# Kernel tuning notes

Hardware: AMD Instinct MI355X
Metric: run time of the kernel (lower is better)

Reference implementation:

```python
import math
import jax, jax.numpy as jnp
from jax import lax
import numpy as np

D_MODEL = 1024
BATCH = 1
SEQ = 16384
DEPTH = 1

EPS = 1e-6
SSM_WIDTH = 512
SSM_GROUP = 16
SSM_GROUPS = SSM_WIDTH // SSM_GROUP
SSM_STATE = 64
DT_MIN = 1e-3
DT_MAX = 1e-1
NSA_HEADS = 8
NSA_KV_HEADS = 2
GQA_RATIO = NSA_HEADS // NSA_KV_HEADS
HEAD_DIM = 64
NSA_WIDTH = NSA_HEADS * HEAD_DIM
KV_WIDTH = NSA_KV_HEADS * HEAD_DIM
CMP_LEN = 32
CMP_STRIDE = 16
CMP_HIDDEN = 256
SLC_LEN = 64
N_SEL = 16
N_LOCAL = 2
WINDOW = 512
Q_BLOCK = 128
BIG = 1e4
REL_BUCKETS = 32
REL_MAX_DIST = 128
D_FF = -(-8 * D_MODEL // (3 * 256)) * 256

IN_SIZES = [SSM_WIDTH, NSA_WIDTH] + [KV_WIDTH] * 6 + [3 * NSA_HEADS, 2 * D_MODEL]
IN_COLS = sum(IN_SIZES)
IN_SPLITS = [int(v) for v in np.cumsum(IN_SIZES)[:-1]]


def rmsnorm(x, g):
    x32 = x.astype(jnp.float32)
    y = x32 * lax.rsqrt(jnp.mean(x32 * x32, axis=-1, keepdims=True) + EPS)
    return (y * g.astype(jnp.float32)).astype(x.dtype)


def masked_softmax(logits, mask):
    l = jnp.where(mask, logits.astype(jnp.float32), -1e30)
    m = jnp.max(l, axis=-1, keepdims=True)
    p = jnp.exp(l - m) * mask
    return p / jnp.maximum(jnp.sum(p, axis=-1, keepdims=True), 1e-30)


def t5_bucket(dist):
    n = jnp.maximum(dist, 0)
    max_exact = REL_BUCKETS // 2
    nf = jnp.maximum(n, 1).astype(jnp.float32)
    large = max_exact + (jnp.log(nf / max_exact) / math.log(REL_MAX_DIST / max_exact)
                         * (REL_BUCKETS - max_exact)).astype(jnp.int32)
    large = jnp.minimum(large, REL_BUCKETS - 1)
    return jnp.where(n < max_exact, n, large)


def head_bias(rel_bias, dist):
    b = rel_bias.astype(jnp.float32)[t5_bucket(dist)]
    b = b.reshape(dist.shape + (NSA_KV_HEADS, GQA_RATIO))
    return jnp.transpose(b, (2, 3, 0, 1))


def s5_mixer(u, a_re, a_im, log_dt, b_re, b_im, c_re, c_im, d, w_glu):
    bsz, s, _ = u.shape
    f32 = jnp.float32
    lam = lax.complex(a_re.astype(f32), a_im.astype(f32))
    dt = jnp.exp(log_dt.astype(f32))[:, None]
    lam_bar = jnp.exp(lam * dt)
    b = lax.complex(b_re.astype(f32), b_im.astype(f32))
    b_bar = ((lam_bar - 1.0) / lam)[..., None] * b
    c = lax.complex(c_re.astype(f32), c_im.astype(f32))
    ug = u.astype(f32).reshape(bsz, s, SSM_GROUPS, SSM_GROUP)
    bu = jnp.einsum("bsgc,gpc->bsgp", ug.astype(jnp.complex64), b_bar)
    a = jnp.broadcast_to(lam_bar, bu.shape)

    def combine(e1, e2):
        a1, x1 = e1
        a2, x2 = e2
        return a1 * a2, a2 * x1 + x2

    _, states = lax.associative_scan(combine, (a, bu), axis=1)
    y = jnp.einsum("bsgp,gcp->bsgc", states, c).real \
        + d.astype(f32).reshape(SSM_GROUPS, SSM_GROUP) * ug
    y = y.reshape(bsz, s, SSM_WIDTH).astype(u.dtype)
    z = jax.nn.gelu(y)
    return z * jax.nn.sigmoid(z @ w_glu)


def compress(k, pos, w1, w2):
    bsz, s = k.shape[0], k.shape[1]
    n_cmp = (s - CMP_LEN) // CMP_STRIDE + 1
    idx = np.arange(n_cmp)[:, None] * CMP_STRIDE + np.arange(CMP_LEN)[None, :]
    blocks = k[:, idx] + pos[None, None, :, None, :]
    blocks = jnp.transpose(blocks, (0, 1, 3, 2, 4)).reshape(bsz, n_cmp, NSA_KV_HEADS, CMP_LEN * HEAD_DIM)
    return jax.nn.gelu(blocks @ w1) @ w2


def nsa_mixer(q, kc, vc, ks, vs, kw, vw, gates, rel_bias):
    bsz, s = q.shape[0], q.shape[1]
    n_cmp = kc.shape[1]
    n_slc = s // SLC_LEN
    n_sel = min(N_SEL, n_slc)
    n_qblk = s // Q_BLOCK
    cmp_end = jnp.asarray(np.arange(n_cmp) * CMP_STRIDE + CMP_LEN - 1, dtype=jnp.int32)
    ratio = SLC_LEN // CMP_STRIDE
    front = CMP_LEN // CMP_STRIDE - 1
    w_ov = [float(v) for v in np.convolve(np.ones(ratio), np.ones(CMP_LEN // CMP_STRIDE))]
    back = ratio * n_slc + len(w_ov) - 1 - front - n_cmp
    ks_t = jnp.transpose(ks.reshape(bsz, n_slc, SLC_LEN, NSA_KV_HEADS, HEAD_DIM), (0, 3, 1, 2, 4))
    vs_t = jnp.transpose(vs.reshape(bsz, n_slc, SLC_LEN, NSA_KV_HEADS, HEAD_DIM), (0, 3, 1, 2, 4))
    pad_w = ((0, 0), (WINDOW, 0), (0, 0), (0, 0))
    kw_pad = jnp.pad(kw, pad_w)
    vw_pad = jnp.pad(vw, pad_w)
    tab_t = rel_bias.astype(jnp.float32).T.reshape(NSA_KV_HEADS, GQA_RATIO, REL_BUCKETS)
    bi = jnp.arange(bsz).reshape(bsz, 1, 1, 1)
    gi = jnp.arange(NSA_KV_HEADS).reshape(1, NSA_KV_HEADS, 1, 1)
    gi6 = jnp.arange(NSA_KV_HEADS).reshape(1, NSA_KV_HEADS, 1, 1, 1, 1)
    ri6 = jnp.arange(GQA_RATIO).reshape(1, 1, GQA_RATIO, 1, 1, 1)
    blk = jnp.arange(n_slc)

    def block(i):
        s0 = i * Q_BLOCK
        t = s0 + jnp.arange(Q_BLOCK)
        qb = lax.dynamic_slice_in_dim(q, s0, Q_BLOCK, axis=1)
        gb = lax.dynamic_slice_in_dim(gates, s0, Q_BLOCK, axis=1)
        dist_c = t[:, None] - cmp_end[None, :]
        logit_c = jnp.einsum("bqgrd,bngd->bgrqn", qb, kc) + head_bias(rel_bias, dist_c)
        p_c = masked_softmax(logit_c, dist_c >= 0)
        o_c = jnp.einsum("bgrqn,bngd->bqgrd", p_c.astype(vc.dtype), vc)
        imp = jnp.pad(p_c.sum(axis=2), ((0, 0), (0, 0), (0, 0), (front, back)))
        p_slc = sum(w_ov[o] * imp[..., o:o + ratio * n_slc:ratio] for o in range(len(w_ov)))
        cur = t // SLC_LEN
        valid = blk[None, :] <= cur[:, None]
        forced = valid & ((blk[None, :] == 0) | (blk[None, :] >= cur[:, None] - (N_LOCAL - 1)))
        score = jnp.where(forced, BIG, jnp.where(valid, p_slc, -BIG))
        _, sel = lax.top_k(score, n_sel)
        ks_g = ks_t[bi, gi, sel]
        vs_g = vs_t[bi, gi, sel]
        pos_s = sel[..., None] * SLC_LEN + jnp.arange(SLC_LEN)
        dist_s = t[None, None, :, None, None] - pos_s
        bias_s = tab_t[gi6, ri6, t5_bucket(dist_s)[:, :, None]]
        logit_s = jnp.einsum("bqgrd,bgqksd->bgrqks", qb, ks_g) + bias_s
        kflat = n_sel * SLC_LEN
        p_s = masked_softmax(logit_s.reshape(bsz, NSA_KV_HEADS, GQA_RATIO, Q_BLOCK, kflat),
                             (dist_s >= 0).reshape(bsz, NSA_KV_HEADS, 1, Q_BLOCK, kflat))
        o_s = jnp.einsum("bgrqk,bgqkd->bqgrd", p_s.astype(vs.dtype),
                         vs_g.reshape(bsz, NSA_KV_HEADS, Q_BLOCK, kflat, HEAD_DIM))
        kwb = lax.dynamic_slice_in_dim(kw_pad, s0, WINDOW + Q_BLOCK, axis=1)
        vwb = lax.dynamic_slice_in_dim(vw_pad, s0, WINDOW + Q_BLOCK, axis=1)
        pos_w = s0 - WINDOW + jnp.arange(WINDOW + Q_BLOCK)
        dist_w = t[:, None] - pos_w[None, :]
        mask_w = (dist_w >= 0) & (dist_w < WINDOW) & (pos_w[None, :] >= 0)
        logit_w = jnp.einsum("bqgrd,bkgd->bgrqk", qb, kwb) + head_bias(rel_bias, dist_w)
        p_w = masked_softmax(logit_w, mask_w)
        o_w = jnp.einsum("bgrqk,bkgd->bqgrd", p_w.astype(vw.dtype), vwb)
        o = gb[..., 0:1] * o_c + gb[..., 1:2] * o_s + gb[..., 2:3] * o_w
        return o.reshape(bsz, Q_BLOCK, NSA_WIDTH)

    out = lax.map(block, jnp.arange(n_qblk))
    return jnp.transpose(out, (1, 0, 2, 3)).reshape(bsz, s, NSA_WIDTH)


def setup_inputs(seed: int = 0) -> dict:
    key = jax.random.key(seed)
    ks = jax.random.split(key, 32)
    nrm = lambda k, shape, scale: jax.random.normal(k, shape, jnp.float32) * scale
    L = DEPTH
    n_idx = jnp.arange(SSM_STATE, dtype=jnp.float32)
    return {
        "x": nrm(ks[0], (BATCH, SEQ, D_MODEL), 1.0),
        "norm_mix_g": 1.0 + nrm(ks[1], (L, D_MODEL), 0.01),
        "w_in": nrm(ks[2], (L, D_MODEL, IN_COLS), D_MODEL ** -0.5),
        "ssm_a_re": -0.5 + nrm(ks[3], (L, SSM_GROUPS, SSM_STATE), 0.01),
        "ssm_a_im": math.pi * n_idx + nrm(ks[4], (L, SSM_GROUPS, SSM_STATE), 0.01),
        "ssm_log_dt": jax.random.uniform(ks[5], (L, SSM_GROUPS), jnp.float32,
                                         math.log(DT_MIN), math.log(DT_MAX)),
        "ssm_b_re": nrm(ks[6], (L, SSM_GROUPS, SSM_STATE, SSM_GROUP), (2 * SSM_GROUP) ** -0.5),
        "ssm_b_im": nrm(ks[7], (L, SSM_GROUPS, SSM_STATE, SSM_GROUP), (2 * SSM_GROUP) ** -0.5),
        "ssm_c_re": nrm(ks[8], (L, SSM_GROUPS, SSM_GROUP, SSM_STATE), SSM_STATE ** -0.5),
        "ssm_c_im": nrm(ks[9], (L, SSM_GROUPS, SSM_GROUP, SSM_STATE), SSM_STATE ** -0.5),
        "ssm_d": nrm(ks[10], (L, SSM_WIDTH), 1.0),
        "ssm_w_glu": nrm(ks[11], (L, SSM_WIDTH, SSM_WIDTH), SSM_WIDTH ** -0.5),
        "w_up_ssm": nrm(ks[12], (L, SSM_WIDTH, D_MODEL), SSM_WIDTH ** -0.5),
        "cmp_pos_k": nrm(ks[13], (L, CMP_LEN, HEAD_DIM), 0.1),
        "cmp_pos_v": nrm(ks[14], (L, CMP_LEN, HEAD_DIM), 0.1),
        "cmp_w1_k": nrm(ks[15], (L, CMP_LEN * HEAD_DIM, CMP_HIDDEN), (CMP_LEN * HEAD_DIM) ** -0.5),
        "cmp_w2_k": nrm(ks[16], (L, CMP_HIDDEN, HEAD_DIM), CMP_HIDDEN ** -0.5),
        "cmp_w1_v": nrm(ks[17], (L, CMP_LEN * HEAD_DIM, CMP_HIDDEN), (CMP_LEN * HEAD_DIM) ** -0.5),
        "cmp_w2_v": nrm(ks[18], (L, CMP_HIDDEN, HEAD_DIM), CMP_HIDDEN ** -0.5),
        "rel_bias": nrm(ks[19], (REL_BUCKETS, NSA_HEADS), 0.5),
        "w_up_nsa": nrm(ks[20], (L, NSA_WIDTH, D_MODEL), NSA_WIDTH ** -0.5),
        "w_out": nrm(ks[21], (L, D_MODEL, D_MODEL), D_MODEL ** -0.5),
        "norm_ffn_g": 1.0 + nrm(ks[22], (L, D_MODEL), 0.01),
        "w_ffn_gate": nrm(ks[23], (L, D_MODEL, D_FF), D_MODEL ** -0.5),
        "w_ffn_up": nrm(ks[24], (L, D_MODEL, D_FF), D_MODEL ** -0.5),
        "w_ffn_down": nrm(ks[25], (L, D_FF, D_MODEL), D_FF ** -0.5),
        "norm_final_g": 1.0 + nrm(ks[26], (D_MODEL,), 0.01),
    }


def reference(x, norm_mix_g, w_in, ssm_a_re, ssm_a_im, ssm_log_dt, ssm_b_re, ssm_b_im,
              ssm_c_re, ssm_c_im, ssm_d, ssm_w_glu, w_up_ssm, cmp_pos_k, cmp_pos_v,
              cmp_w1_k, cmp_w2_k, cmp_w1_v, cmp_w2_v, rel_bias, w_up_nsa, w_out,
              norm_ffn_g, w_ffn_gate, w_ffn_up, w_ffn_down, norm_final_g):
    bsz, s, _ = x.shape
    kv_shape = (bsz, s, NSA_KV_HEADS, HEAD_DIM)
    for l in range(DEPTH):
        h = rmsnorm(x, norm_mix_g[l])
# ... rest of the reference not shown
```

## Files before the change

kernel.hip:

```cpp
#include <hip/hip_runtime.h>
#include <hip/hip_cooperative_groups.h>
#include <cstdio>
#include <cstdint>
namespace cg = cooperative_groups;

#ifndef MK_N_LAUNCHES
#define MK_N_LAUNCHES 1
#endif

namespace pg8 {
#define PG8_LAS __attribute__((address_space(3)))
typedef unsigned short bf16_t;
typedef short bf16x8 __attribute__((ext_vector_type(8)));
typedef float f32x4 __attribute__((ext_vector_type(4)));
typedef unsigned u32x4 __attribute__((ext_vector_type(4)));
constexpr int BM = 256, BK = 64, HALF = 128, HTB = HALF * BK * 2, STAGE_BYTES = 8 * HTB, NXCD = 8, WGM = 8;

__host__ __device__ __forceinline__ int lds_byte(int r, int c) { const int st = (r >> 4) * 2 + (c >> 5), rr = r & 15, cc = c & 31, ob = rr * 64 + cc * 2; return st * 1024 + (ob ^ (((ob >> 9) & 1) << 5)); }
__host__ __device__ __forceinline__ void stage_rc(int b, int& R, int& C) { const int st = b / 1024, sb = b % 1024, swz = sb ^ (((sb >> 9) & 1) << 5); R = (st >> 1) * 16 + swz / 64; C = (st & 1) * 32 + (swz % 64) / 2; }
__host__ __device__ __forceinline__ int perm32(int rho) { const int n = rho >> 4, i = rho & 15; return 8 * (i >> 2) + 4 * n + (i & 3); }

struct Unit { int pm, pn, ks, seg; };
struct Gemm { const bf16_t* A; const bf16_t* Bt; int M, N, K, ld; const bf16_t* A2; const bf16_t* Bt2; };

// ... 583 lines not shown
__device__ __forceinline__ float max16(const f32x16& a) {
    const float m0 = fmaxf(fmaxf(a[0], a[1]), fmaxf(a[2], a[3])), m1 = fmaxf(fmaxf(a[4], a[5]), fmaxf(a[6], a[7])), m2 = fmaxf(fmaxf(a[8], a[9]), fmaxf(a[10], a[11])), m3 = fmaxf(fmaxf(a[12], a[13]), fmaxf(a[14], a[15]));
    return fmaxf(fmaxf(m0, m1), fmaxf(m2, m3)); }
__device__ __forceinline__ float sum16(const f32x16& a) {
    const float s0 = (a[0] + a[1]) + (a[2] + a[3]), s1 = (a[4] + a[5]) + (a[6] + a[7]), s2 = (a[8] + a[9]) + (a[10] + a[11]), s3 = (a[12] + a[13]) + (a[14] + a[15]);
    return (s0 + s1) + (s2 + s3); }
__device__ __forceinline__ int fenc(float f) { int k = __float_as_int(f); return k ^ ((k >> 31) & 0x7fffffff); }
__device__ __forceinline__ float fdec(int k) { return __int_as_float(k ^ ((k >> 31) & 0x7fffffff)); }
#define MFMA32(a, b, c) __builtin_amdgcn_mfma_f32_32x32x16_bf16((a), (b), (c), 0, 0, 0)
#define MFMA16(a, b, c) __builtin_amdgcn_mfma_f32_16x16x32_bf16((a), (b), (c), 0, 0, 0)
#define DPPI(x, ctrl) __builtin_amdgcn_update_dpp(0, (x), (ctrl), 0xF, 0xF, false)

struct AttnPtrs { const bf16* Q; const bf16* KCB; const bf16x8* VTC; const bf16* KW; const bf16x8* VTW; const bf16* KS; const bf16x8* VTS; const bf16* GN; bf16* O; };

__device__ __forceinline__ void attn_stageA(const AttnPtrs& P, int lane, int wave, int tile0, int g, LAS unsigned char* lds) {
    const int hi = lane >> 5, c32 = lane & 31, ti = c32 >> 2, hr = c32 & 3, h = g * 4 + hr, t0 = tile0 + 8 * wave, t = t0 + ti;
    LAS float* scores = (LAS float*)(lds + AT_SC) + (8 * wave) * SCS; const LAS float* BT = (const LAS float*)(lds + AT_BT); LAS int* sel = (LAS int*)(lds + AT_SEL) + (8 * wave) * 16;
    for (int k = lane; k < 8 * SCS / 4; k += 64) ((LAS f32x4*)scores)[k] = (f32x4){0.f, 0.f, 0.f, 0.f};
    bf16x8 bq[4];
#pragma unroll
    for (int ks = 0; ks < 4; ++ks) bq[ks] = *(const bf16x8*)(P.Q + (size_t)t * 512 + h * 64 + 16 * ks + 8 * hi);
    const float cb = BT[hr * 256 + 64];
    const float g0 = bf2f(P.GN[(size_t)t * 32 + h * 3 + 0]), g2 = bf2f(P.GN[(size_t)t * 32 + h * 3 + 2]);
    {   LAS float* XR = (LAS float*)(lds + AT_LIST);
        for (int i = wave * 64 + lane; i < 4 * XRN; i += NWAVES * 64) { const int hh = i / XRN, d = 575 - (i - hh * XRN); XR[i] = (d < 0 || d >= 512) ? -1e30f : BT[hh * 256 + 191 - min(d, 127)]; } }
    LDS_WAIT();
    const int tid = wave * 64 + lane; LAS unsigned char* tb = lds + AT_TILE;
    const int ldrow = tid >> 3, ldch = tid & 7; const unsigned stoff = (tid < 256) ? (unsigned)(ldrow * 128 + ((ldch ^ (ldrow & 7)) << 4)) : (unsigned)(8192 + (tid - 256) * 16);
    const unsigned kof = (unsigned)(c32 * 128), ksw = (unsigned)(c32 & 7);
#define KFRAG(buf, ks) (*(const LAS bf16x8*)(tb + (buf) * 4096 + kof + ((((ks) * 2 + hi) ^ ksw) << 4)))
#define VFRAG(buf, f) (*(const LAS bf16x8*)(tb + 8192 + (buf) * 4096 + ((f) * 64 + lane) * 16))
#define STAGE_LOAD(Kp, kmax, VTp, gmax, n0v) ((tid < 256) ? *(const v4u*)((Kp) + (size_t)min((n0v) + ldrow, (kmax)) * 64 + ldch * 8) : *(const v4u*)((VTp) + (size_t)min((n0v) >> 5, (gmax)) * 256 + (tid - 256)))
#define STAGE_WRITE(v, buf) (*(LAS v4u*)(tb + (buf) * 4096 + stoff) = (v))
#define PVACC(o0v, o1v, buf, a) do { const bf16x8 p0_ = pack8(a[0], a[1], a[2], a[3], a[4], a[5], a[6], a[7]), p1_ = pack8(a[8], a[9], a[10], a[11], a[12], a[13], a[14], a[15]); \
        o0v = MFMA32(VFRAG(buf, 0), p0_, o0v); o0v = MFMA32(VFRAG(buf, 1), p1_, o0v); o1v = MFMA32(VFRAG(buf, 2), p0_, o1v); o1v = MFMA32(VFRAG(buf, 3), p1_, o1v); } while (0)
    constexpr float SM_THR = 8.0f;
#define REF_EVENT(a, mref, started, d, fs) { const float tm_ = xmax32(max16(a)); const bool need_ = started ? (tm_ > SM_THR) : (tm_ > -1e29f); d = 0.f; fs = 1.f; \
        if (__any(need_)) { d = need_ ? tm_ : 0.f; fs = (need_ && started) ? __builtin_amdgcn_exp2f(-d) : 1.f; mref += d; started = started || need_; _Pragma("unroll") for (int r = 0; r < 16; ++r) a[r] -= d; } }
    const int ncb = (tile0 + 63 >= 31) ? min((tile0 + 63 - 31) / 16 + 1, NCMP) : 0, ntc = (ncb + 31) >> 5;
    const int nfar = (t0 >= 144) ? (t0 - 144) / 16 + 1 : 0;
#define CSCORE(a, buf, n0v, farv, refv) do { { const float ini_ = ((farv) ? cb : 0.f) - (refv); _Pragma("unroll") for (int r = 0; r < 16; ++r) a[r] = ini_; } \
        _Pragma("unroll") for (int ks = 0; ks < 4; ++ks) a = MFMA32(KFRAG(buf, ks), bq[ks], a); \
        if (!(farv)) { _Pragma("unroll") for (int r = 0; r < 16; ++r) { const int dist = t - (16 * ((n0v) + crow(r, hi)) + 31); a[r] += BT[hr * 256 + 191 - max(min(dist, 127), -1)]; } } } while (0)
#define STAGE_PROLOGUE(Kp, kmax, VTp, gmax, nbase, ntl) v4u RA, RB; { RA = STAGE_LOAD(Kp, kmax, VTp, gmax, nbase); STAGE_WRITE(RA, 0); RB = STAGE_LOAD(Kp, kmax, VTp, gmax, (nbase) + 32 * min(1, (ntl) - 1)); __syncthreads(); }
    float mc = 0.f, lc = 0.f; bool stc = false;
    if (ntc > 0) {
        STAGE_PROLOGUE(P.KCB, 1023, P.VTC, 31, 0, ntc)
#define C1STEP(iv, BUF, RL, RW) { const int i = (iv); if (i >= ntc) break; const int n0 = 32 * i; RL = STAGE_LOAD(P.KCB, 1023, P.VTC, 31, 32 * min(i + 2, ntc - 1)); \
            const bool far = (n0 + 32 <= nfar); f32x16 a; CSCORE(a, BUF, n0, far, mc); \
            float d_, fs_; REF_EVENT(a, mc, stc, d_, fs_) lc *= fs_; \
            _Pragma("unroll") for (int r = 0; r < 16; ++r) a[r] = __builtin_amdgcn_exp2f(a[r]); \
            lc += xsum32(sum16(a)); STAGE_WRITE(RW, (BUF) ^ 1); __syncthreads(); }
        for (int ib = 0; ; ib += 2) { C1STEP(ib, 0, RA, RB) C1STEP(ib + 1, 1, RB, RA) }
#undef C1STEP
    }
    {   const float invl = 1.0f / fmaxf(lc, 1e-30f); f32x16 oc0 = {}, oc1 = {}; float carry = 0.f;
#define CIMP(a, n0v) do { float mq[4], cq[4]; \
            _Pragma("unroll") for (int qg = 0; qg < 4; ++qg) { float mv = (2.0f * (a[4 * qg] + a[4 * qg + 1] + a[4 * qg + 2]) + a[4 * qg + 3]) * invl, cv = a[4 * qg + 3] * invl; \
                mv += __int_as_float(DPPI(__float_as_int(mv), 0xB1)); mv += __int_as_float(DPPI(__float_as_int(mv), 0x4E)); \
                cv += __int_as_float(DPPI(__float_as_int(cv), 0xB1)); cv += __int_as_float(DPPI(__float_as_int(cv), 0x4E)); mq[qg] = mv; cq[qg] = cv; } \
            float oth[4]; \
            _Pragma("unroll") for (int qg = 0; qg < 4; ++qg) { auto rr = __builtin_amdgcn_permlane32_swap(__float_as_uint(cq[qg]), __float_as_uint(cq[qg]), false, false); oth[qg] = __uint_as_float(hi ? rr[0] : rr[1]); } \
            _Pragma("unroll") for (int qg = 0; qg < 4; ++qg) { const float tot = mq[qg] + (hi ? oth[qg] : (qg ? oth[qg - 1] : carry)); if (hr == 0) scores[ti * SCS + (((n0v) + 8 * qg + 4 * hi) >> 2)] = tot; } \
            carry = oth[3]; } while (0)
        if (ntc > 0) {
            STAGE_PROLOGUE(P.KCB, 1023, P.VTC, 31, 0, ntc)
#define C2STEP(iv, BUF, RL, RW) { const int i = (iv); if (i >= ntc) break; const int n0 = 32 * i; RL = STAGE_LOAD(P.KCB, 1023, P.VTC, 31, 32 * min(i + 2, ntc - 1)); \
                const bool far = (n0 + 32 <= nfar); f32x16 a; CSCORE(a, BUF, n0, far, mc); \
                _Pragma("unroll") for (int r = 0; r < 16; ++r) a[r] = __builtin_amdgcn_exp2f(a[r]); \
                CIMP(a, n0); PVACC(oc0, oc1, BUF, a); STAGE_WRITE(RW, (BUF) ^ 1); __syncthreads(); }
            for (int ib = 0; ; ib += 2) { C2STEP(ib, 0, RA, RB) C2STEP(ib + 1, 1, RB, RA) }
#undef C2STEP
            { const int jn = ntc * 8; if (jn < 256 && hi == 0 && hr == 0) scores[ti * SCS + jn] = carry; }
        }
#undef CIMP
        {   LAS unsigned char* park = lds + AT_PARK + (((8 * wave + ti) * 4 + hr) * 64) * 2;
            const float gs = g0 * invl;
#pragma unroll
            for (int d0 = 0; d0 < 2; ++d0)
#pragma unroll
                for (int r4 = 0; r4 < 4; ++r4) { const f32x16& Wd = d0 ? oc1 : oc0; const int dim = 32 * d0 + 8 * r4 + 4 * hi;
                    *(LAS unsigned long long*)(park + dim * 2) = (unsigned long long)cvt_pk_bf16(Wd[4 * r4] * gs, Wd[4 * r4 + 1] * gs) | ((unsigned long long)cvt_pk_bf16(Wd[4 * r4 + 2] * gs, Wd[4 * r4 + 3] * gs) << 32); } } }
#undef CSCORE
    {   float mw = 0.f, lw = 0.f; bool stw = false; f32x16 o0 = {}, o1 = {};
        const int nlo = max(t0 - 511, 0) & ~31, nhi = (t0 + 7) & ~31;
        const int nlb = max(tile0 - 511, 0) & ~31, ntw = (((tile0 + 63) & ~31) - nlb) / 32 + 1;
        const LAS float* xrb = (const LAS float*)(lds + AT_LIST) + hr * XRN + (575 - ti + 4 * hi);
        STAGE_PROLOGUE(P.KW, S - 1, P.VTW, 511, nlb, ntw)
#define WSTEP(iv, BUF, RL, RW) { const int i = (iv); if (i >= ntw) break; const int n0 = nlb + 32 * i; RL = STAGE_LOAD(P.KW, S - 1, P.VTW, 511, nlb + 32 * min(i + 2, ntw - 1)); \
            if (n0 >= nlo && n0 <= nhi) { const bool mid = (n0 >= t0 - 504) && (n0 <= t0 - 144); \
                f32x16 a; if (mid) { const float ini_ = cb - mw; _Pragma("unroll") for (int r = 0; r < 16; ++r) a[r] = ini_; } \
                else { const LAS float* xr_ = xrb + (n0 - t0); _Pragma("unroll") for (int r = 0; r < 16; ++r) a[r] = xr_[(r & 3) + 8 * (r >> 2)] - mw; } \
                _Pragma("unroll") for (int ks = 0; ks < 4; ++ks) a = MFMA32(KFRAG(BUF, ks), bq[ks], a); \
                float d_, fs_; REF_EVENT(a, mw, stw, d_, fs_) if (fs_ != 1.f || d_ != 0.f) { lw *= fs_; o0 = o0 * fs_; o1 = o1 * fs_; } \
                _Pragma("unroll") for (int r = 0; r < 16; ++r) a[r] = __builtin_amdgcn_exp2f(a[r]); \
                lw += xsum32(sum16(a)); PVACC(o0, o1, BUF, a); } \
            STAGE_WRITE(RW, (BUF) ^ 1); __syncthreads(); }
        for (int ib = 0; ; ib += 2) { WSTEP(ib, 0, RA, RB) WSTEP(ib + 1, 1, RB, RA) }
#undef WSTEP
        const float sc = g2 / fmaxf(lw, 1e-30f);
        LAS unsigned char* park = lds + AT_PARK + (((8 * wave + ti) * 4 + hr) * 64) * 2;
#pragma unroll
        for (int d0 = 0; d0 < 2; ++d0)
#pragma unroll
            for (int r4 = 0; r4 < 4; ++r4) { const f32x16& Od = d0 ? o1 : o0; const int dim = 32 * d0 + 8 * r4 + 4 * hi; const unsigned long long w = *(const LAS unsigned long long*)(park + dim * 2); const unsigned lo = (unsigned)w, hw = (unsigned)(w >> 32);
                *(LAS unsigned long long*)(park + dim * 2) = (unsigned long long)cvt_pk_bf16(bflo(lo) + Od[4 * r4] * sc, bfhi(lo) + Od[4 * r4 + 1] * sc) | ((unsigned long long)cvt_pk_bf16(bflo(hw) + Od[4 * r4 + 2] * sc, bfhi(hw) + Od[4 * r4 + 3] * sc) << 32); } }
#undef REF_EVENT
#undef STAGE_PROLOGUE
#undef PVACC
#undef KFRAG
#undef VFRAG
#undef STAGE_LOAD
#undef STAGE_WRITE
    LDS_WAIT();
    {   const int cur = tile0 >> 6, i = lane >> 3, s8 = lane & 7;
        if (cur + 1 <= 16) { for (int e = lane; e < 8 * 16; e += 64) sel[e] = e & 15; }
        else {
            float sv[32];
#pragma unroll
            for (int k = 0; k < 32; ++k) { const int j = s8 + 8 * k; sv[k] = (j >= 1 && j <= cur - 2) ? scores[i * SCS + j] : -3e38f; }
            if (s8 == 0) { sel[i * 16 + 0] = 0; sel[i * 16 + 1] = cur - 1; sel[i * 16 + 2] = cur; }
            for (int it = 3; it < 16; ++it) {
                float bv = sv[0]; int bj = s8;
#pragma unroll
                for (int k = 1; k < 32; ++k) if (sv[k] > bv) { bv = sv[k]; bj = s8 + 8 * k; }
#define SEL_STEP(ctrl) { const float ov = __int_as_float(DPPI(__float_as_int(bv), ctrl)); const int oj = DPPI(bj, ctrl); if (ov > bv || (ov == bv && oj < bj)) { bv = ov; bj = oj; } }
                SEL_STEP(0xB1) SEL_STEP(0x4E) SEL_STEP(0x141)
#undef SEL_STEP
                if (s8 == 0) sel[i * 16 + it] = bj;
#pragma unroll
                for (int k = 0; k < 32; ++k) if (bj == s8 + 8 * k) sv[k] = -3e38f;
            }
        }
    }
}

__device__ __forceinline__ void s_scores(const bf16x8 (&kf)[8], const bf16x8 q0, const bf16x8 q1, bool cst, float cbs, const LAS float* BT, int hd, int tt, int j, int q, f32x4 (&sa)[4]) {
    if (cst) {
#pragma unroll
        for (int mt = 0; mt < 4; ++mt) sa[mt] = (f32x4){cbs, cbs, cbs, cbs}; }
    else { const LAS float* xb = BT + hd * 256 + (191 - tt + 64 * j + 4 * q);
#pragma unroll
        for (int mt = 0; mt < 4; ++mt)
#pragma unroll
            for (int r = 0; r < 4; ++r) sa[mt][r] = xb[16 * mt + r]; }
#pragma unroll
    for (int mt = 0; mt < 4; ++mt) { sa[mt] = MFMA16(kf[mt * 2], q0, sa[mt]); sa[mt] = MFMA16(kf[mt * 2 + 1], q1, sa[mt]); }
}
template <bool MASKED> __device__ __forceinline__ void s_softmax(f32x4 (&sa)[4], float& tm, float& ls) {
    tm = sa[0][0];
#pragma unroll
    for (int mt = 0; mt < 4; ++mt)
#pragma unroll
        for (int r = 0; r < 4; ++r) tm = fmaxf(tm, sa[mt][r]);
    tm = xmax32(xmax16(tm)); ls = 0.f;
#pragma unroll
    for (int mt = 0; mt < 4; ++mt)
#pragma unroll
        for (int r = 0; r < 4; ++r) { const float e = __builtin_amdgcn_exp2f(sa[mt][r] - tm); sa[mt][r] = (!MASKED || sa[mt][r] > -1e29f) ? e : 0.f; ls += sa[mt][r]; }
    ls = xsum32(xsum16(ls));
}
__device__ __forceinline__ void load_kf(const AttnPtrs& P, int lane, int j, bf16x8 (&kf)[8]) {
    const bf16* kp = P.KS + (size_t)(64 * j + (lane & 15)) * 64 + 8 * (lane >> 4);
#pragma unroll
    for (int mt = 0; mt < 4; ++mt) { kf[mt * 2] = *(const bf16x8*)(kp + (size_t)mt * 16 * 64); kf[mt * 2 + 1] = *(const bf16x8*)(kp + (size_t)mt * 16 * 64 + 32); }
}
__device__ __forceinline__ void load_vf(const AttnPtrs& P, int lane, int j, bf16x8 (&vf)[8]) {
    const bf16x8* vt = P.VTS + (size_t)j * 8 * 64 + lane;
#pragma unroll
    for (int e = 0; e < 8; ++e) vf[e] = vt[e * 64];
}
__device__ __forceinline__ void s_chunk(const bf16x8 (&kf)[8], const bf16x8 (&vf)[8], int j, int ch, int n, bool cst, float cbs, const LAS float* BT, const LAS unsigned short* list,
                                        const LAS unsigned char* qt, unsigned char* slab, int tile0, int c, int q, int hd, int hs) {
    const int sidx = 4 * ch + (c >> 2); const bool valid = sidx < n; const int sl = (int)list[j * 64 + (valid ? sidx : 0)]; const int tokl = sl / 13, r = tokl * 4 + hd;
    const LAS unsigned char* qr = qt + r * 128; const bf16x8 q0 = *(const LAS bf16x8*)(qr + ((q ^ (r & 7)) << 4)), q1 = *(const LAS bf16x8*)(qr + (((q + 4) ^ (r & 7)) << 4));
    f32x4 sa[4]; s_scores(kf, q0, q1, cst, cbs, BT, hd, tile0 + tokl, j, q, sa);
    float tm, ls; s_softmax<false>(sa, tm, ls);
    const bf16x8 p0 = pack8(sa[0][0], sa[0][1], sa[0][2], sa[0][3], sa[1][0], sa[1][1], sa[1][2], sa[1][3]), p1 = pack8(sa[2][0], sa[2][1], sa[2][2], sa[2][3], sa[3][0], sa[3][1], sa[3][2], sa[3][3]);
    unsigned char* po = slab + ((size_t)(sl * 4 + hd) * 64 + 16 * q) * 2;
    unsigned pw[8];
#pragma unroll
    for (int dt = 0; dt < 4; ++dt) { f32x4 oa = {0.f, 0.f, 0.f, 0.f}; oa = MFMA16(vf[dt * 2], p0, oa); oa = MFMA16(vf[dt * 2 + 1], p1, oa); pw[2 * dt] = cvt_pk_bf16(oa[0], oa[1]); pw[2 * dt + 1] = cvt_pk_bf16(oa[2], oa[3]); }
    if (valid) { *(v4u*)po = (v4u){pw[0], pw[1], pw[2], pw[3]}; *(v4u*)(po + 16) = (v4u){pw[4], pw[5], pw[6], pw[7]}; }
    if (valid && q == 0) *(f32x2*)(slab + PML_OFF + (size_t)(sl * 4 + hd) * 8) = (f32x2){tm, ls};
}
__device__ __forceinline__ void attn_stageB(const AttnPtrs& P, int lane, int wave, int tile0, int g, LAS unsigned char* lds, unsigned char* slab) {
    const int T = tile0 >> 6, c = lane & 15, q = lane >> 4, hd = c & 3, hs = g * 4 + hd;
    if (T <= 15) return;
    LAS unsigned* cnt = (LAS unsigned*)(lds + AT_CNT); const LAS unsigned short* list = (const LAS unsigned short*)(lds + AT_LIST); const LAS float* BT = (const LAS float*)(lds + AT_BT);
    const LAS unsigned char* qt = lds + AT_SC;
    const float cbs = BT[hd * 256 + 64];
#define GRAB_ISSUE(tv) { tv = 0; if (lane == 0) tv = (int)__hip_atomic_fetch_add(&cnt[0], 1u, __ATOMIC_RELAXED, __HIP_MEMORY_SCOPE_WORKGROUP); }
#define GRAB_TAKE(tv, jv, nv) { jv = (int)__builtin_amdgcn_readfirstlane(tv) + 1; nv = 0; if (jv <= T - 2) nv = (int)__builtin_amdgcn_readfirstlane((int)cnt[jv]); }
    bf16x8 KA[8], VA[8], KB[8], VB[8];
    int jc, nc, jn, nn;
    { int t0_, t1_; GRAB_ISSUE(t0_) GRAB_ISSUE(t1_) GRAB_TAKE(t0_, jc, nc) if (jc > T - 2) return; GRAB_TAKE(t1_, jn, nn) }
    load_kf(P, lane, jc, KA); load_vf(P, lane, jc, VA);
    load_kf(P, lane, min(jn, T - 2), KB); load_vf(P, lane, min(jn, T - 2), VB);
#define BSTEP(KX, VX) { int t2_; GRAB_ISSUE(t2_) \
        { const bool cst = (jc <= T - 3);        \
          if (nc > 0) s_chunk(KX, VX, jc, 0, nc, cst, cbs, BT, list, qt, slab, tile0, c, q, hd, hs); \
          if (nc > 4) s_chunk(KX, VX, jc, 1, nc, cst, cbs, BT, list, qt, slab, tile0, c, q, hd, hs); \
          if (nc > 8) { _Pragma("unroll 1") for (int ch = 2; 4 * ch < nc; ++ch) s_chunk(KX, VX, jc, ch, nc, cst, cbs, BT, list, qt, slab, tile0, c, q, hd, hs); } } \
        int j2_, n2_; GRAB_TAKE(t2_, j2_, n2_) \
        load_kf(P, lane, min(j2_, T - 2), KX); load_vf(P, lane, min(j2_, T - 2), VX); \
        jc = jn; nc = nn; jn = j2_; nn = n2_; }
    do { BSTEP(KA, VA) BSTEP(KB, VB) } while (jc <= T - 2);
#undef BSTEP
#undef GRAB_ISSUE
#undef GRAB_TAKE
}
struct SState { float M, L; f32x4 O[4]; };
__device__ __forceinline__ void s_merge(SState& st, float m, float l, const f32x4 (&o)[4]) {
    const float mn = fmaxf(st.M, m), a0 = __builtin_amdgcn_exp2f(st.M - mn), a1 = __builtin_amdgcn_exp2f(m - mn);
    st.L = st.L * a0 + l * a1; st.M = mn;
#pragma unroll
    for (int dt = 0; dt < 4; ++dt) st.O[dt] = st.O[dt] * a0 + o[dt] * a1;
}
__device__ __forceinline__ void attn_stageC_forced(const AttnPtrs& P, int lane, int wave, int tile0, int g, LAS unsigned char* lds, SState (&st)[2]) {
    const int T = tile0 >> 6, c = lane & 15, q = lane >> 4, hd = c & 3, hs = g * 4 + hd; const LAS float* BT = (const LAS float*)(lds + AT_BT); const float cbs = BT[hd * 256 + 64];
    bf16x8 q0[2], q1[2];
#pragma unroll
    for (int k = 0; k < 2; ++k) { const int tt = tile0 + 8 * wave + 4 * k + (c >> 2); q0[k] = *(const bf16x8*)(P.Q + (size_t)tt * 512 + hs * 64 + 8 * q); q1[k] = *(const bf16x8*)(P.Q + (size_t)tt * 512 + hs * 64 + 32 + 8 * q);
        st[k].M = -1e30f; st[k].L = 0.f;
#pragma unroll
        for (int dt = 0; dt < 4; ++dt) st[k].O[dt] = (f32x4){0.f, 0.f, 0.f, 0.f}; }
    const int nf = T <= 15 ? T + 1 : 3;
    auto fblk = [&](int it) -> int { return T <= 15 ? it : (it == 0 ? 0 : (it == 1 ? T - 1 : T)); };
    bf16x8 kf[8], vf[8]; load_kf(P, lane, fblk(0), kf); load_vf(P, lane, fblk(0), vf);
#pragma unroll 1
    for (int it = 0; it < nf; ++it) { const int j = fblk(it);
        bf16x8 kn[8]; load_kf(P, lane, fblk(min(it + 1, nf - 1)), kn);
        const bool cst = (j <= T - 3);
#pragma unroll
        for (int k = 0; k < 2; ++k) { const int tt = tile0 + 8 * wave + 4 * k + (c >> 2);
            f32x4 sa[4]; s_scores(kf, q0[k], q1[k], cst, cbs, BT, hd, tt, j, q, sa);
            float tm, ls; s_softmax<true>(sa, tm, ls);
            const bf16x8 p0 = pack8(sa[0][0], sa[0][1], sa[0][2], sa[0][3], sa[1][0], sa[1][1], sa[1][2], sa[1][3]), p1 = pack8(sa[2][0], sa[2][1], sa[2][2], sa[2][3], sa[3][0], sa[3][1], sa[3][2], sa[3][3]);
            f32x4 ob[4];
#pragma unroll
            for (int dt = 0; dt < 4; ++dt) { ob[dt] = (f32x4){0.f, 0.f, 0.f, 0.f}; ob[dt] = MFMA16(vf[dt * 2], p0, ob[dt]); ob[dt] = MFMA16(vf[dt * 2 + 1], p1, ob[dt]); }
            s_merge(st[k], tm, ls, ob); }
#pragma unroll
        for (int e = 0; e < 8; ++e) kf[e] = kn[e];
        if (it + 1 < nf) load_vf(P, lane, fblk(it + 1), vf);
    }
}
__device__ __forceinline__ void attn_stageC_forced_lds(const AttnPtrs& P, int lane, int wave, int tile0, int g, LAS unsigned char* lds, SState (&st)[2]) {
    const int T = tile0 >> 6, c = lane & 15, q = lane >> 4, hd = c & 3, hs = g * 4 + hd; const LAS float* BT = (const LAS float*)(lds + AT_BT); const float cbs = BT[hd * 256 + 64];
    bf16x8 q0[2], q1[2];
#pragma unroll
    for (int k = 0; k < 2; ++k) { const int r = (8 * wave + 4 * k + (c >> 2)) * 4 + hd; const LAS unsigned char* qr = lds + AT_SC + r * 128;
        q0[k] = *(const LAS bf16x8*)(qr + ((q ^ (r & 7)) << 4)); q1[k] = *(const LAS bf16x8*)(qr + (((q + 4) ^ (r & 7)) << 4));
        st[k].M = -1e30f; st[k].L = 0.f;
#pragma unroll
        for (int dt = 0; dt < 4; ++dt) st[k].O[dt] = (f32x4){0.f, 0.f, 0.f, 0.f}; }
#pragma unroll
    for (int it = 0; it < 3; ++it) { const int j = it == 0 ? 0 : (it == 1 ? T - 1 : T); const LAS unsigned char* fb = lds + (it == 2 ? AT_TILE : AT_SC + 32768 + 16384 * it);
        bf16x8 kf[8], vf[8];
#pragma unroll
        for (int mt = 0; mt < 4; ++mt) { const int row = 16 * mt + c; kf[mt * 2] = *(const LAS bf16x8*)(fb + row * 128 + ((q ^ (row & 7)) << 4)); kf[mt * 2 + 1] = *(const LAS bf16x8*)(fb + row * 128 + (((q + 4) ^ (row & 7)) << 4)); }
#pragma unroll
        for (int e = 0; e < 8; ++e) vf[e] = *(const LAS bf16x8*)(fb + 8192 + (e * 64 + lane) * 16);
        const bool cst = (it == 0);
#pragma unroll
        for (int k = 0; k < 2; ++k) { const int tt = tile0 + 8 * wave + 4 * k + (c >> 2);
            f32x4 sa[4]; s_scores(kf, q0[k], q1[k], cst, cbs, BT, hd, tt, j, q, sa);
            float tm, ls; s_softmax<true>(sa, tm, ls);
            const bf16x8 p0 = pack8(sa[0][0], sa[0][1], sa[0][2], sa[0][3], sa[1][0], sa[1][1], sa[1][2], sa[1][3]), p1 = pack8(sa[2][0], sa[2][1], sa[2][2], sa[2][3], sa[3][0], sa[3][1], sa[3][2], sa[3][3]);
            f32x4 ob[4];
#pragma unroll
            for (int dt = 0; dt < 4; ++dt) { ob[dt] = (f32x4){0.f, 0.f, 0.f, 0.f}; ob[dt] = MFMA16(vf[dt * 2], p0, ob[dt]); ob[dt] = MFMA16(vf[dt * 2 + 1], p1, ob[dt]); }
            s_merge(st[k], tm, ls, ob); } }
}
__device__ __forceinline__ void attn_stageC_merge(const AttnPtrs& P, int lane, int wave, int tile0, int g, LAS unsigned char* lds, const unsigned char* slab, SState (&st)[2]) {
    const int T = tile0 >> 6, c = lane & 15, q = lane >> 4, hd = c & 3, hs = g * 4 + hd;
#pragma unroll
    for (int k = 0; k < 2; ++k) { const int tok = 8 * wave + 4 * k + (c >> 2), tt = tile0 + tok;
        if (T > 15) {
#pragma unroll
            for (int b0 = 0; b0 < 13; b0 += 13) {
                f32x2 mlv[13]; v4u ow[13][2];
#pragma unroll
                for (int bb = 0; bb < 13; ++bb) if (b0 + bb < 13) { const int sl = tok * 13 + b0 + bb;
                    mlv[bb] = *(const f32x2*)(slab + PML_OFF + (size_t)(sl * 4 + hd) * 8);
                    const unsigned char* po = slab + ((size_t)(sl * 4 + hd) * 64 + 16 * q) * 2; ow[bb][0] = *(const v4u*)po; ow[bb][1] = *(const v4u*)(po + 16); }
#pragma unroll
                for (int bb = 0; bb < 13; ++bb) if (b0 + bb < 13) { f32x4 ob[4];
                    ob[0] = (f32x4){bflo(ow[bb][0].x), bfhi(ow[bb][0].x), bflo(ow[bb][0].y), bfhi(ow[bb][0].y)}; ob[1] = (f32x4){bflo(ow[bb][0].z), bfhi(ow[bb][0].z), bflo(ow[bb][0].w), bfhi(ow[bb][0].w)};
                    ob[2] = (f32x4){bflo(ow[bb][1].x), bfhi(ow[bb][1].x), bflo(ow[bb][1].y), bfhi(ow[bb][1].y)}; ob[3] = (f32x4){bflo(ow[bb][1].z), bfhi(ow[bb][1].z), bflo(ow[bb][1].w), bfhi(ow[bb][1].w)};
                    s_merge(st[k], mlv[bb].x, mlv[bb].y, ob); } } }
        const float g1 = bf2f(P.GN[(size_t)tt * 32 + hs * 3 + 1]) / fmaxf(st[k].L, 1e-30f);
        LAS unsigned char* park = lds + AT_PARK + ((tok * 4 + hd) * 64 + 4 * q) * 2;
#pragma unroll
        for (int dt = 0; dt < 4; ++dt) { const unsigned long long w = *(const LAS unsigned long long*)(park + dt * 32); const unsigned lo = (unsigned)w, hw = (unsigned)(w >> 32);
            const unsigned o0 = cvt_pk_bf16(bflo(lo) + g1 * st[k].O[dt][0], bfhi(lo) + g1 * st[k].O[dt][1]), o1 = cvt_pk_bf16(bflo(hw) + g1 * st[k].O[dt][2], bfhi(hw) + g1 * st[k].O[dt][3]);
            *(LAS unsigned long long*)(park + dt * 32) = (unsigned long long)o0 | ((unsigned long long)o1 << 32); } }
    LDS_WAIT();
#pragma unroll
    for (int e = 0; e < 4; ++e) { const int idx = lane + 64 * e, tokl = idx >> 5, piece = idx & 31;
// ... 10 lines not shown
                v = pbias[bk * 8 + g * 4 + hh] * 1.4426950408889634f; }
            BT[i] = v; } }
    __syncthreads();
    AttnPtrs P;
    {   const bf16* KVH = (const bf16*)(ws + WS_KVH);
        P.Q = (const bf16*)(ws + WS_Q); P.KCB = (const bf16*)(ws + WS_KCB) + (size_t)g * 1024 * 64; P.VTC = (const bf16x8*)(ws + WS_VTC) + (size_t)g * 32 * 4 * 64;
        P.KW = KVH + (size_t)(8 + g) * S * 64; P.VTW = (const bf16x8*)(ws + WS_VTW) + (size_t)g * 512 * 4 * 64; P.GN = (const bf16*)(ws + WS_GN);
        P.KS = nullptr; P.VTS = nullptr; P.O = nullptr; }
    attn_stageA(P, lane, wave, tile0, g, lds);
    __syncthreads();
    unsigned char* ws2 = ws;
    {   const bf16* KVH = (const bf16*)(ws2 + WS_KVH);
        P.Q = (const bf16*)(ws2 + WS_Q); P.KS = KVH + (size_t)(4 + g) * S * 64; P.VTS = (const bf16x8*)(ws2 + WS_VTS) + (size_t)g * 256 * 8 * 64; P.GN = (const bf16*)(ws2 + WS_GN); P.O = (bf16*)(ws2 + WS_O);
        P.KCB = nullptr; P.VTC = nullptr; P.KW = nullptr; P.VTW = nullptr; }
    unsigned char* slab = ((blockIdx.x < 128) ? (unsigned char*)F.out : ws2 + WS_PSLAB) + soff;
    if (T > 15) {
        LAS unsigned* cnt = (LAS unsigned*)(lds + AT_CNT); LAS unsigned short* list = (LAS unsigned short*)(lds + AT_LIST); const LAS int* sel = (const LAS int*)(lds + AT_SEL);
        const int tok = F.tid >> 3;
        v4u qv[4];
#pragma unroll
        for (int e = 0; e < 4; ++e) { const int idx = F.tid + 512 * e, row = idx >> 3, piece = idx & 7; qv[e] = *(const v4u*)((const unsigned char*)P.Q + (size_t)(tile0 + (row >> 2)) * 1024 + g * 512 + (row & 3) * 128 + piece * 16); }
#pragma unroll
        for (int e = 0; e < 2; ++e) { const int b = (F.tid & 7) * 2 + e;
            if (b >= 3) { const int j = sel[tok * 16 + b]; const unsigned pos = __hip_atomic_fetch_add(&cnt[j], 1u, __ATOMIC_RELAXED, __HIP_MEMORY_SCOPE_WORKGROUP); list[j * 64 + pos] = (unsigned short)(tok * 13 + b - 3); } }
#pragma unroll
        for (int e = 0; e < 4; ++e) { const int idx = F.tid + 512 * e, row = idx >> 3, piece = idx & 7; *(LAS v4u*)(lds + AT_SC + row * 128 + ((piece ^ (row & 7)) << 4)) = qv[e]; }
        {   v4u fk[3], fv[3];
#pragma unroll
            for (int e = 0; e < 3; ++e) { const int j = e == 0 ? 0 : (e == 1 ? T - 1 : T); fk[e] = *(const v4u*)((const unsigned char*)P.KS + (size_t)j * 8192 + F.tid * 16); fv[e] = *(const v4u*)((const unsigned char*)P.VTS + (size_t)j * 8192 + F.tid * 16); }
            const int row = F.tid >> 3, piece = F.tid & 7;
#pragma unroll
            for (int e = 0; e < 3; ++e) { LAS unsigned char* fb = lds + (e == 2 ? AT_TILE : AT_SC + 32768 + 16384 * e); *(LAS v4u*)(fb + row * 128 + ((piece ^ (row & 7)) << 4)) = fk[e]; *(LAS v4u*)(fb + 8192 + F.tid * 16) = fv[e]; } }
        __syncthreads(); }
    attn_stageB(P, lane, wave, tile0, g, lds, slab);
    SState st[2];
    if (T > 15) attn_stageC_forced_lds(P, lane, wave, tile0, g, lds, st); else attn_stageC_forced(P, lane, wave, tile0, g, lds, st);
    asm volatile("s_waitcnt vmcnt(0)" ::: "memory");
    __syncthreads();
    __builtin_amdgcn_fence(__ATOMIC_ACQUIRE, "agent");
    attn_stageC_merge(P, lane, wave, tile0, g, lds, slab, st);
    __syncthreads();
}

#define XB_TMO      128
#define XB_XCNT(j)  (256  + 64 * (j))
#define XB_XSUB(j)  (1280 + 64 * (j))
#define XB_XGEN(j)  (2304 + 64 * (j))
#define XB_TOP      3328
#define XB_TOPGEN   3392
#define XCD_BAR_WORDS 3456
#define XB_SPIN_CAP (1u << 22)
__device__ __forceinline__ unsigned xb_ld(unsigned* p)              { return __hip_atomic_load(p, __ATOMIC_RELAXED, __HIP_MEMORY_SCOPE_AGENT); }
__device__ __forceinline__ unsigned xb_add(unsigned* p, unsigned v) { return __hip_atomic_fetch_add(p, v, __ATOMIC_RELAXED, __HIP_MEMORY_SCOPE_AGENT); }
__device__ __forceinline__ unsigned xb_xcc_id() { return (unsigned)__builtin_amdgcn_s_getreg((3 << 11) | 20) & 0xFu; }
#define XB_SPIN(cond, bar) do { unsigned _sp = 0; while (cond) { __builtin_amdgcn_s_sleep(1); \
    if ((++_sp & 255u) == 0u) { if (xb_ld(&(bar)[XB_TMO])) break; if (_sp > XB_SPIN_CAP) { atomicAdd(&(bar)[XB_TMO], 1u); break; } } } } while (0)
struct XcdBarrier { unsigned* bar; unsigned x; volatile LAS unsigned* st; };
__device__ __forceinline__ XcdBarrier xcd_barrier_post(unsigned* bar, volatile LAS unsigned* st) {
    XcdBarrier b; b.bar = bar; b.x = xb_xcc_id(); b.st = st;
    if (threadIdx.x == 0) (void)xb_add(&bar[XB_XCNT(b.x)], 1u);
    return b;
}
__device__ __forceinline__ void xcd_barrier_complete(unsigned* bar, unsigned x, unsigned& nloc, unsigned& nx) {
    const unsigned G = gridDim.x * gridDim.y * gridDim.z;
    unsigned sum, cnt, mine, sp = 0u;
    for (;;) {
        sum = 0u; cnt = 0u; mine = 0u;
#pragma unroll
        for (unsigned j = 0; j < 16; ++j) { const unsigned c = xb_ld(&bar[XB_XCNT(j)]); sum += c; cnt += (c > 0u) ? 1u : 0u; mine = (j == x) ? c : mine; }
// ... 152 lines not shown
```

Baseline: 1.037 ms.

## Hoist LDS fragment loads and seed selected-block softmax with forced-branch max

Compressed and window attention loops now load K and V fragments from LDS into registers up front, with an explicit lgkmcnt wait. This is meant to overlap LDS latency with the exp and scoring work. Separately, the forced selection branches (stage C) now run before stage B and publish their per-row running max to LDS. Stage B's selected-block scoring subtracts that max up front, which skips the separate softmax max-reduction and recomputes only when the sum overflows. The reorder adds a barrier and an LDS region, and the fallback path adds a second scoring pass in rare cases.

```diff
diff --git a/kernel.hip b/kernel.hip
--- a/kernel.hip
+++ b/kernel.hip
@@ -639,15 +639,18 @@
 #define VFRAG(buf, f) (*(const LAS bf16x8*)(tb + 8192 + (buf) * 4096 + ((f) * 64 + lane) * 16))
 #define STAGE_LOAD(Kp, kmax, VTp, gmax, n0v) ((tid < 256) ? *(const v4u*)((Kp) + (size_t)min((n0v) + ldrow, (kmax)) * 64 + ldch * 8) : *(const v4u*)((VTp) + (size_t)min((n0v) >> 5, (gmax)) * 256 + (tid - 256)))
 #define STAGE_WRITE(v, buf) (*(LAS v4u*)(tb + (buf) * 4096 + stoff) = (v))
-#define PVACC(o0v, o1v, buf, a) do { const bf16x8 p0_ = pack8(a[0], a[1], a[2], a[3], a[4], a[5], a[6], a[7]), p1_ = pack8(a[8], a[9], a[10], a[11], a[12], a[13], a[14], a[15]); \
-        o0v = MFMA32(VFRAG(buf, 0), p0_, o0v); o0v = MFMA32(VFRAG(buf, 1), p1_, o0v); o1v = MFMA32(VFRAG(buf, 2), p0_, o1v); o1v = MFMA32(VFRAG(buf, 3), p1_, o1v); } while (0)
+#define FRAG_WAIT(fr) asm volatile("s_waitcnt lgkmcnt(0)" : "+v"(fr[0]), "+v"(fr[1]), "+v"(fr[2]), "+v"(fr[3]) :: "memory")
+#define KLOAD(kfr, buf) bf16x8 kfr[4]; { _Pragma("unroll") for (int ks = 0; ks < 4; ++ks) kfr[ks] = KFRAG(buf, ks); FRAG_WAIT(kfr); }
+#define VLOAD(vfr, buf) bf16x8 vfr[4]; { _Pragma("unroll") for (int f = 0; f < 4; ++f) vfr[f] = VFRAG(buf, f); }
+#define PVACC(o0v, o1v, vfr, a) do { const bf16x8 p0_ = pack8(a[0], a[1], a[2], a[3], a[4], a[5], a[6], a[7]), p1_ = pack8(a[8], a[9], a[10], a[11], a[12], a[13], a[14], a[15]); FRAG_WAIT(vfr); \
+        o0v = MFMA32(vfr[0], p0_, o0v); o0v = MFMA32(vfr[1], p1_, o0v); o1v = MFMA32(vfr[2], p0_, o1v); o1v = MFMA32(vfr[3], p1_, o1v); } while (0)
     constexpr float SM_THR = 8.0f;
 #define REF_EVENT(a, mref, started, d, fs) { const float tm_ = xmax32(max16(a)); const bool need_ = started ? (tm_ > SM_THR) : (tm_ > -1e29f); d = 0.f; fs = 1.f; \
         if (__any(need_)) { d = need_ ? tm_ : 0.f; fs = (need_ && started) ? __builtin_amdgcn_exp2f(-d) : 1.f; mref += d; started = started || need_; _Pragma("unroll") for (int r = 0; r < 16; ++r) a[r] -= d; } }
     const int ncb = (tile0 + 63 >= 31) ? min((tile0 + 63 - 31) / 16 + 1, NCMP) : 0, ntc = (ncb + 31) >> 5;
     const int nfar = (t0 >= 144) ? (t0 - 144) / 16 + 1 : 0;
-#define CSCORE(a, buf, n0v, farv, refv) do { { const float ini_ = ((farv) ? cb : 0.f) - (refv); _Pragma("unroll") for (int r = 0; r < 16; ++r) a[r] = ini_; } \
-        _Pragma("unroll") for (int ks = 0; ks < 4; ++ks) a = MFMA32(KFRAG(buf, ks), bq[ks], a); \
+#define CSCORE(a, buf, n0v, farv, refv) do { KLOAD(kfr_, buf) { const float ini_ = ((farv) ? cb : 0.f) - (refv); _Pragma("unroll") for (int r = 0; r < 16; ++r) a[r] = ini_; } \
+        _Pragma("unroll") for (int ks = 0; ks < 4; ++ks) a = MFMA32(kfr_[ks], bq[ks], a); \
         if (!(farv)) { _Pragma("unroll") for (int r = 0; r < 16; ++r) { const int dist = t - (16 * ((n0v) + crow(r, hi)) + 31); a[r] += BT[hr * 256 + 191 - max(min(dist, 127), -1)]; } } } while (0)
 #define STAGE_PROLOGUE(Kp, kmax, VTp, gmax, nbase, ntl) v4u RA, RB; { RA = STAGE_LOAD(Kp, kmax, VTp, gmax, nbase); STAGE_WRITE(RA, 0); RB = STAGE_LOAD(Kp, kmax, VTp, gmax, (nbase) + 32 * min(1, (ntl) - 1)); __syncthreads(); }
     float mc = 0.f, lc = 0.f; bool stc = false;
@@ -673,9 +676,9 @@
         if (ntc > 0) {
             STAGE_PROLOGUE(P.KCB, 1023, P.VTC, 31, 0, ntc)
 #define C2STEP(iv, BUF, RL, RW) { const int i = (iv); if (i >= ntc) break; const int n0 = 32 * i; RL = STAGE_LOAD(P.KCB, 1023, P.VTC, 31, 32 * min(i + 2, ntc - 1)); \
-                const bool far = (n0 + 32 <= nfar); f32x16 a; CSCORE(a, BUF, n0, far, mc); \
+                const bool far = (n0 + 32 <= nfar); f32x16 a; CSCORE(a, BUF, n0, far, mc); VLOAD(vfr_, BUF) \
                 _Pragma("unroll") for (int r = 0; r < 16; ++r) a[r] = __builtin_amdgcn_exp2f(a[r]); \
-                CIMP(a, n0); PVACC(oc0, oc1, BUF, a); STAGE_WRITE(RW, (BUF) ^ 1); __syncthreads(); }
+                CIMP(a, n0); PVACC(oc0, oc1, vfr_, a); STAGE_WRITE(RW, (BUF) ^ 1); __syncthreads(); }
             for (int ib = 0; ; ib += 2) { C2STEP(ib, 0, RA, RB) C2STEP(ib + 1, 1, RB, RA) }
 #undef C2STEP
             { const int jn = ntc * 8; if (jn < 256 && hi == 0 && hr == 0) scores[ti * SCS + jn] = carry; }
@@ -698,10 +701,10 @@
             if (n0 >= nlo && n0 <= nhi) { const bool mid = (n0 >= t0 - 504) && (n0 <= t0 - 144); \
                 f32x16 a; if (mid) { const float ini_ = cb - mw; _Pragma("unroll") for (int r = 0; r < 16; ++r) a[r] = ini_; } \
                 else { const LAS float* xr_ = xrb + (n0 - t0); _Pragma("unroll") for (int r = 0; r < 16; ++r) a[r] = xr_[(r & 3) + 8 * (r >> 2)] - mw; } \
-                _Pragma("unroll") for (int ks = 0; ks < 4; ++ks) a = MFMA32(KFRAG(BUF, ks), bq[ks], a); \
+                { KLOAD(kfr_, BUF) _Pragma("unroll") for (int ks = 0; ks < 4; ++ks) a = MFMA32(kfr_[ks], bq[ks], a); } VLOAD(vfr_, BUF) \
                 float d_, fs_; REF_EVENT(a, mw, stw, d_, fs_) if (fs_ != 1.f || d_ != 0.f) { lw *= fs_; o0 = o0 * fs_; o1 = o1 * fs_; } \
                 _Pragma("unroll") for (int r = 0; r < 16; ++r) a[r] = __builtin_amdgcn_exp2f(a[r]); \
-                lw += xsum32(sum16(a)); PVACC(o0, o1, BUF, a); } \
+                lw += xsum32(sum16(a)); PVACC(o0, o1, vfr_, a); } \
             STAGE_WRITE(RW, (BUF) ^ 1); __syncthreads(); }
         for (int ib = 0; ; ib += 2) { WSTEP(ib, 0, RA, RB) WSTEP(ib + 1, 1, RB, RA) }
 #undef WSTEP
@@ -715,6 +718,9 @@
 #undef REF_EVENT
 #undef STAGE_PROLOGUE
 #undef PVACC
+#undef KLOAD
+#undef FRAG_WAIT
+#undef VLOAD
 #undef KFRAG
 #undef VFRAG
 #undef STAGE_LOAD
@@ -742,15 +748,15 @@
     }
 }
 
-__device__ __forceinline__ void s_scores(const bf16x8 (&kf)[8], const bf16x8 q0, const bf16x8 q1, bool cst, float cbs, const LAS float* BT, int hd, int tt, int j, int q, f32x4 (&sa)[4]) {
+__device__ __forceinline__ void s_scores(const bf16x8 (&kf)[8], const bf16x8 q0, const bf16x8 q1, bool cst, float cbs, const LAS float* BT, int hd, int tt, int j, int q, float sub, f32x4 (&sa)[4]) {
     if (cst) {
 #pragma unroll
-        for (int mt = 0; mt < 4; ++mt) sa[mt] = (f32x4){cbs, cbs, cbs, cbs}; }
+        for (int mt = 0; mt < 4; ++mt) { const float ini = cbs - sub; sa[mt] = (f32x4){ini, ini, ini, ini}; } }
     else { const LAS float* xb = BT + hd * 256 + (191 - tt + 64 * j + 4 * q);
 #pragma unroll
         for (int mt = 0; mt < 4; ++mt)
 #pragma unroll
-            for (int r = 0; r < 4; ++r) sa[mt][r] = xb[16 * mt + r]; }
+            for (int r = 0; r < 4; ++r) sa[mt][r] = xb[16 * mt + r] - sub; }
 #pragma unroll
     for (int mt = 0; mt < 4; ++mt) { sa[mt] = MFMA16(kf[mt * 2], q0, sa[mt]); sa[mt] = MFMA16(kf[mt * 2 + 1], q1, sa[mt]); }
 }
@@ -781,8 +787,28 @@
                                         const LAS unsigned char* qt, unsigned char* slab, int tile0, int c, int q, int hd, int hs) {
     const int sidx = 4 * ch + (c >> 2); const bool valid = sidx < n; const int sl = (int)list[j * 64 + (valid ? sidx : 0)]; const int tokl = sl / 13, r = tokl * 4 + hd;
     const LAS unsigned char* qr = qt + r * 128; const bf16x8 q0 = *(const LAS bf16x8*)(qr + ((q ^ (r & 7)) << 4)), q1 = *(const LAS bf16x8*)(qr + (((q + 4) ^ (r & 7)) << 4));
-    f32x4 sa[4]; s_scores(kf, q0, q1, cst, cbs, BT, hd, tile0 + tokl, j, q, sa);
-    float tm, ls; s_softmax<false>(sa, tm, ls);
+    float tm = ((const LAS float*)(qt + 65536))[r], ls; f32x4 sa[4]; bool second = false;
+#pragma unroll 1
+    for (;;) {
+        s_scores(kf, q0, q1, cst, cbs, BT, hd, tile0 + tokl, j, q, tm, sa);
+        if (second) { float mx = sa[0][0];
+#pragma unroll
+            for (int mt = 0; mt < 4; ++mt)
+#pragma unroll
+                for (int r4 = 0; r4 < 4; ++r4) mx = fmaxf(mx, sa[mt][r4]);
+            mx = xmax32(xmax16(mx)); tm += mx;
+#pragma unroll
+            for (int mt = 0; mt < 4; ++mt)
+#pragma unroll
+                for (int r4 = 0; r4 < 4; ++r4) sa[mt][r4] -= mx; }
+        ls = 0.f;
+#pragma unroll
+        for (int mt = 0; mt < 4; ++mt)
+#pragma unroll
+            for (int r4 = 0; r4 < 4; ++r4) { sa[mt][r4] = __builtin_amdgcn_exp2f(sa[mt][r4]); ls += sa[mt][r4]; }
+        ls = xsum32(xsum16(ls));
+        if (second || !__any(!(ls < 1e30f))) break;
+        second = true; }
     const bf16x8 p0 = pack8(sa[0][0], sa[0][1], sa[0][2], sa[0][3], sa[1][0], sa[1][1], sa[1][2], sa[1][3]), p1 = pack8(sa[2][0], sa[2][1], sa[2][2], sa[2][3], sa[3][0], sa[3][1], sa[3][2], sa[3][3]);
     unsigned char* po = slab + ((size_t)(sl * 4 + hd) * 64 + 16 * q) * 2;
     unsigned pw[8];
@@ -841,7 +867,7 @@
         const bool cst = (j <= T - 3);
 #pragma unroll
         for (int k = 0; k < 2; ++k) { const int tt = tile0 + 8 * wave + 4 * k + (c >> 2);
-            f32x4 sa[4]; s_scores(kf, q0[k], q1[k], cst, cbs, BT, hd, tt, j, q, sa);
+            f32x4 sa[4]; s_scores(kf, q0[k], q1[k], cst, cbs, BT, hd, tt, j, q, 0.f, sa);
             float tm, ls; s_softmax<true>(sa, tm, ls);
             const bf16x8 p0 = pack8(sa[0][0], sa[0][1], sa[0][2], sa[0][3], sa[1][0], sa[1][1], sa[1][2], sa[1][3]), p1 = pack8(sa[2][0], sa[2][1], sa[2][2], sa[2][3], sa[3][0], sa[3][1], sa[3][2], sa[3][3]);
             f32x4 ob[4];
@@ -872,7 +898,7 @@
         const bool cst = (it == 0);
 #pragma unroll
         for (int k = 0; k < 2; ++k) { const int tt = tile0 + 8 * wave + 4 * k + (c >> 2);
-            f32x4 sa[4]; s_scores(kf, q0[k], q1[k], cst, cbs, BT, hd, tt, j, q, sa);
+            f32x4 sa[4]; s_scores(kf, q0[k], q1[k], cst, cbs, BT, hd, tt, j, q, 0.f, sa);
             float tm, ls; s_softmax<true>(sa, tm, ls);
             const bf16x8 p0 = pack8(sa[0][0], sa[0][1], sa[0][2], sa[0][3], sa[1][0], sa[1][1], sa[1][2], sa[1][3]), p1 = pack8(sa[2][0], sa[2][1], sa[2][2], sa[2][3], sa[3][0], sa[3][1], sa[3][2], sa[3][3]);
             f32x4 ob[4];
@@ -949,9 +975,14 @@
 #pragma unroll
             for (int e = 0; e < 3; ++e) { LAS unsigned char* fb = lds + (e == 2 ? AT_TILE : AT_SC + 32768 + 16384 * e); *(LAS v4u*)(fb + row * 128 + ((piece ^ (row & 7)) << 4)) = fk[e]; *(LAS v4u*)(fb + 8192 + F.tid * 16) = fv[e]; } }
         __syncthreads(); }
+    SState st[2];
+    if (T > 15) { attn_stageC_forced_lds(P, lane, wave, tile0, g, lds, st);
+        if (lane < 16) {
+#pragma unroll
+            for (int k = 0; k < 2; ++k) ((LAS float*)(lds + AT_SC + 65536))[(8 * wave + 4 * k + (lane >> 2)) * 4 + (lane & 3)] = st[k].M; }
+        __syncthreads(); }
+    else attn_stageC_forced(P, lane, wave, tile0, g, lds, st);
     attn_stageB(P, lane, wave, tile0, g, lds, slab);
-    SState st[2];
-    if (T > 15) attn_stageC_forced_lds(P, lane, wave, tile0, g, lds, st); else attn_stageC_forced(P, lane, wave, tile0, g, lds, st);
     asm volatile("s_waitcnt vmcnt(0)" ::: "memory");
     __syncthreads();
     __builtin_amdgcn_fence(__ATOMIC_ACQUIRE, "agent");
```

Result: no change. 1.031 ms (-0.5%).
